# Kernel optimization log

Hardware: AMD Instinct MI355X
Metric: run time of the kernel (lower is better)

The kernel has to match this reference:

```python
import math
import jax, jax.numpy as jnp
from jax import lax

D_MODEL = 2048
BATCH = 4
SEQ = 2048
DEPTH = 2
DEC_BATCH = 128
DEC_SEQ = 4

N_EVEN = (DEPTH + 1) // 2
N_ODD = DEPTH // 2
PLE_DIM = 256
D_FF = 4 * D_MODEL
CONV_W = 4
CHUNK = 64
LN_EPS = 1e-5
RMS_EPS = 1e-6
DN_ALPHA = (2 * DEPTH) ** 0.25
DN_BETA = (8 * DEPTH) ** -0.25

A_HEADS = D_MODEL // 256
A_DK = 128
A_DV = 128
A_QK = A_HEADS * A_DK
A_V = A_HEADS * A_DV
LRU_W = D_MODEL // 2
B_BLOCKS = 8
B_BW = LRU_W // B_BLOCKS
LRU_C = 8.0
CONV_CH = 2 * A_QK + A_V + LRU_W
PROJ_E = CONV_CH + A_V + LRU_W + 2 * A_HEADS
MIX_E = A_V + LRU_W
C_HEADS = D_MODEL // 256
C_DK = 128
C_DV = 256
C_QK = C_HEADS * C_DK
C_V = C_HEADS * C_DV
PROJ_O = 2 * C_QK + 2 * C_V + 2 * C_HEADS


F32 = jnp.float32


def layer_norm(x, g, b):
    xf = x.astype(F32)
    mu = jnp.mean(xf, -1, keepdims=True)
    var = jnp.mean(jnp.square(xf - mu), -1, keepdims=True)
    return ((xf - mu) * lax.rsqrt(var + LN_EPS) * g.astype(F32) + b.astype(F32)).astype(x.dtype)


def rms_norm(x, w):
    xf = x.astype(F32)
    return xf * lax.rsqrt(jnp.mean(xf * xf, -1, keepdims=True) + RMS_EPS) * w.astype(F32)


def l2_normalize(x):
    xf = x.astype(F32)
    return xf * lax.rsqrt(jnp.sum(xf * xf, -1, keepdims=True) + 1e-6)


def causal_conv(u, buf, w, b):
    T = u.shape[1]
    full = jnp.concatenate([buf.astype(u.dtype), u], axis=1)
    out = sum(full[:, j:j + T] * w[j] for j in range(CONV_W)) + b
    return out, full[:, T:]


def to_chunks(x, L):
    B, T, H = x.shape[:3]
    x = x.reshape((B, T // L, L, H) + x.shape[3:])
    return jnp.moveaxis(x, (1, 3), (0, 2))


def from_chunks(x):
    x = jnp.moveaxis(x, (0, 2), (1, 3))
    B, NC, L, H = x.shape[:4]
    return x.reshape((B, NC * L, H) + x.shape[4:])


def gated_delta_rule(q, k, v, g, beta, s0, L):
    qc, kc, vc = (to_chunks(t.astype(F32), L) for t in (q, k, v))
    gc = jnp.cumsum(to_chunks(g.astype(F32), L), axis=-1)
    bc = to_chunks(beta.astype(F32), L)
    idx = jnp.arange(L)
    tril = idx[:, None] >= idx[None, :]
    decay = jnp.exp(jnp.where(tril, gc[..., :, None] - gc[..., None, :], -jnp.inf))
    kb = kc * bc[..., None]
    m_strict = jnp.where(idx[:, None] > idx[None, :],
                         jnp.einsum('nbhid,nbhjd->nbhij', kb, kc) * decay, 0.0)
    eye = jnp.eye(L, dtype=F32)
    t_inv = lax.linalg.triangular_solve(eye + m_strict, jnp.broadcast_to(eye, m_strict.shape),
                                        left_side=True, lower=True)
    u = jnp.einsum('nbhij,nbhjd->nbhid', t_inv, vc * bc[..., None])
    w = jnp.einsum('nbhij,nbhjd->nbhid', t_inv, kb * jnp.exp(gc)[..., None])
    qk = jnp.einsum('nbhid,nbhjd->nbhij', qc, kc) * decay

    def step(s, xs):
        q_i, k_i, u_i, w_i, qk_i, g_i = xs
        v_new = u_i - jnp.einsum('bhik,bhkv->bhiv', w_i, s)
        o = (jnp.einsum('bhik,bhkv->bhiv', q_i * jnp.exp(g_i)[..., None], s)
             + jnp.einsum('bhij,bhjv->bhiv', qk_i, v_new))
        g_last = g_i[..., -1:]
        s = (s * jnp.exp(g_last)[..., None]
             + jnp.einsum('bhik,bhiv->bhkv', k_i * jnp.exp(g_last - g_i)[..., None], v_new))
        return s, o

    s_fin, o = lax.scan(step, s0.astype(F32), (qc, kc, u, w, qk, gc))
    return from_chunks(o), s_fin


def rg_lru(x, r_pre, i_pre, lam, h0):
    log_a = -LRU_C * jax.nn.sigmoid(r_pre.astype(F32)) * jax.nn.softplus(-lam.astype(F32))
    a = jnp.exp(log_a)
    bx = jnp.sqrt(-jnp.expm1(2.0 * log_a)) * jax.nn.sigmoid(i_pre.astype(F32)) * x.astype(F32)
    bx = bx.at[:, 0].add(a[:, 0] * h0.astype(F32))

    def combine(left, right):
        a1, b1 = left
        a2, b2 = right
        return a1 * a2, a2 * b1 + b2

    _, h = lax.associative_scan(combine, (a, bx), axis=1)
    return h, h[:, -1]


def mlstm_chunked(q, k, v, ig, fg, c0, n0, m0, L):
    qc, kc, vc = (to_chunks(t.astype(F32), L) for t in (q, k, v))
    igc = to_chunks(ig.astype(F32), L)
    bcum = jnp.cumsum(jax.nn.log_sigmoid(to_chunks(fg.astype(F32), L)), axis=-1)
    idx = jnp.arange(L)
    tril = idx[:, None] >= idx[None, :]
    d_intra = jnp.where(tril, bcum[..., :, None] - bcum[..., None, :] + igc[..., None, :], -jnp.inf)
    g_end = bcum[..., -1:] - bcum + igc
    qk = jnp.einsum('nbhtk,nbhsk->nbhts', qc, kc)

    def step(carry, xs):
        c, n, m = carry
        q_i, k_i, v_i, b_i, d_i, ge_i, qk_i = xs
        inter = b_i + m[..., None]
        m_t = jnp.maximum(inter, jnp.max(d_i, -1))
        e = jnp.exp(inter - m_t)
        s = qk_i * jnp.exp(d_i - m_t[..., None])
        num = (e[..., None] * jnp.einsum('bhtk,bhvk->bhtv', q_i, c)
               + jnp.einsum('bhts,bhsv->bhtv', s, v_i))
        den = e * jnp.einsum('bhtk,bhk->bht', q_i, n) + jnp.sum(s, -1)
        h = num / jnp.maximum(jnp.abs(den), jnp.exp(-m_t))[..., None]
        b_last = b_i[..., -1]
        m_new = jnp.maximum(b_last + m, jnp.max(ge_i, -1))
        sc = jnp.exp(b_last + m - m_new)
        w_s = jnp.exp(ge_i - m_new[..., None])
        c = sc[..., None, None] * c + jnp.einsum('bhs,bhsv,bhsk->bhvk', w_s, v_i, k_i)
        n = sc[..., None] * n + jnp.einsum('bhs,bhsk->bhk', w_s, k_i)
        return (c, n, m_new), h

    (c, n, m), h = lax.scan(step, (c0.astype(F32), n0.astype(F32), m0.astype(F32)),
                            (qc, kc, vc, bcum, d_intra, g_end, qk))
    return from_chunks(h), c, n, m


def delta_lru_mixer(x, conv_buf, s_delta, h_lru, w_in, w_conv, b_conv, a_log, dt_bias, norm_w,
                    w_r, b_r, w_i, b_i, lam, w_out, L):
    B, T, _ = x.shape
    proj = x @ w_in
    s1 = CONV_CH
    s2 = s1 + A_V
    s3 = s2 + LRU_W
    s4 = s3 + A_HEADS
    conv_in, z, gate, a_pre, b_pre = jnp.split(proj, [s1, s2, s3, s4], axis=-1)
    conv_out, conv_new = causal_conv(conv_in, conv_buf, w_conv, b_conv)
    q, k, v, xr = jnp.split(conv_out, [A_QK, 2 * A_QK, 2 * A_QK + A_V], axis=-1)
    q = l2_normalize(jax.nn.silu(q).reshape(B, T, A_HEADS, A_DK)) * (A_DK ** -0.5)
    k = l2_normalize(jax.nn.silu(k).reshape(B, T, A_HEADS, A_DK))
    v = jax.nn.silu(v).reshape(B, T, A_HEADS, A_DV)
    g = -jnp.exp(a_log.astype(F32)) * jax.nn.softplus(a_pre.astype(F32) + dt_bias.astype(F32))
    beta = jax.nn.sigmoid(b_pre.astype(F32))
    o, s_new = gated_delta_rule(q, k, v, g, beta, s_delta, L)
    y_a = (rms_norm(o, norm_w) * jax.nn.silu(z.reshape(B, T, A_HEADS, A_DV).astype(F32))).reshape(B, T, A_V)
    xb = xr.reshape(B, T, B_BLOCKS, B_BW)
    r_pre = jnp.einsum('btnc,ncd->btnd', xb, w_r).reshape(B, T, LRU_W) + b_r
    i_pre = jnp.einsum('btnc,ncd->btnd', xb, w_i).reshape(B, T, LRU_W) + b_i
    h, h_last = rg_lru(xr, r_pre, i_pre, lam, h_lru)
    y_b = h * jax.nn.gelu(gate.astype(F32))
    y = jnp.concatenate([y_a, y_b], axis=-1).astype(x.dtype) @ w_out
    return y, conv_new, s_new, h_last


def mlstm_mixer(x, c0, n0, m0, w_in, b_ig, b_fg, norm_w, w_out, L):
    B, T, _ = x.shape
    proj = x @ w_in
    cuts = [C_QK, 2 * C_QK, 2 * C_QK + C_V, 2 * C_QK + 2 * C_V, 2 * C_QK + 2 * C_V + C_HEADS]
    q, k, v, o_pre, ig, fg = jnp.split(proj, cuts, axis=-1)
    q = q.reshape(B, T, C_HEADS, C_DK)
    k = k.reshape(B, T, C_HEADS, C_DK) * (C_DK ** -0.5)
    v = v.reshape(B, T, C_HEADS, C_DV)
    ig = ig.astype(F32) + b_ig.astype(F32)
    fg = fg.astype(F32) + b_fg.astype(F32)
    h, c, n, m = mlstm_chunked(q, k, v, ig, fg, c0, n0, m0, L)
    y = rms_norm(h, norm_w.reshape(C_HEADS, C_DV)) * jax.nn.sigmoid(o_pre.reshape(B, T, C_HEADS, C_DV).astype(F32))
    y = y.reshape(B, T, C_V).astype(x.dtype) @ w_out
    return y, c, n, m


def run_trunk(x, p, conv, delta, lru, mc, mn, mm, W):
    T = x.shape[1]
    L = math.gcd(T, CHUNK)
    conv_o, delta_o, lru_o, mc_o, mn_o, mm_o = [], [], [], [], [], []
    for layer in range(DEPTH):
        j = layer // 2
        if layer % 2 == 0:
            mix, cb, sd, hl = delta_lru_mixer(
                x, conv[j], delta[j], lru[j], W['w_in_e'][j], W['w_conv_e'][j], W['b_conv_e'][j],
                W['a_log_e'][j], W['dt_bias_e'][j], W['delta_norm_e'][j], W['lru_wr_e'][j],
                W['lru_br_e'][j], W['lru_wi_e'][j], W['lru_bi_e'][j], W['lru_lambda_e'][j],
                W['w_out_e'][j], L)
            conv_o.append(cb)
            delta_o.append(sd)
            lru_o.append(hl)
        else:
            mix, c, n, m = mlstm_mixer(
                x, mc[j], mn[j], mm[j], W['w_in_o'][j], W['b_ig_o'][j], W['b_fg_o'][j],
                W['mlstm_norm_o'][j], W['w_out_o'][j], L)
            mc_o.append(c)
            mn_o.append(n)
            mm_o.append(m)
        h = layer_norm(DN_ALPHA * x + mix.astype(x.dtype), W['ln1_g'][layer], W['ln1_b'][layer])
        ff = jnp.square(jax.nn.relu(h @ W['w_up'][layer])) @ W['w_down'][layer]
        h = layer_norm(DN_ALPHA * h + ff, W['ln2_g'][layer], W['ln2_b'][layer])
        gate = jax.nn.sigmoid((h @ W['w_ple_gate'][layer]).astype(F32))
        x = (h.astype(F32) + gate * (p[layer] @ W['w_ple'][layer]).astype(F32)).astype(x.dtype)
    return (x, jnp.stack(conv_o), jnp.stack(delta_o), jnp.stack(lru_o),
            jnp.stack(mc_o), jnp.stack(mn_o), jnp.stack(mm_o))


def setup_inputs(seed: int = 0) -> dict:
    key = jax.random.key(seed)
    ks = iter(jax.random.split(key, 48))

# ... rest of the reference not shown
```

## Files before the change

### kernel.hip

```cpp
#include <hip/hip_runtime.h>
#include <hip/hip_cooperative_groups.h>
#include <cstdio>
#include <cstdint>
namespace cg = cooperative_groups;

#ifndef PROBE_MASK
#define PROBE_MASK 0
#endif
#define PROBE_P (-1)
#define PROBE_SUB 0
#ifndef MK_N_LAUNCHES
#define MK_N_LAUNCHES 1
#endif

namespace pg8 {
#define PG8_LAS __attribute__((address_space(3)))
typedef unsigned short bf16_t;
typedef short bf16x8 __attribute__((ext_vector_type(8)));
typedef float f32x4 __attribute__((ext_vector_type(4)));
typedef unsigned u32x4 __attribute__((ext_vector_type(4)));
constexpr int BM = 256, BK = 64, HALF = 128, HTB = HALF * BK * 2, STAGE_BYTES = 8 * HTB, NXCD = 8, WGM = 8;

__host__ __device__ __forceinline__ int lds_byte(int r, int c) { const int st = (r >> 4) * 2 + (c >> 5), rr = r & 15, cc = c & 31, ob = rr * 64 + cc * 2; return st * 1024 + (ob ^ (((ob >> 9) & 1) << 5)); }
__host__ __device__ __forceinline__ void stage_rc(int b, int& R, int& C) { const int st = b / 1024, sb = b % 1024, swz = sb ^ (((sb >> 9) & 1) << 5); R = (st >> 1) * 16 + swz / 64; C = (st & 1) * 32 + (swz % 64) / 2; }
// ... 392 lines not shown
struct Args { const float* in[35]; float* out; unsigned char* ws; int ph_lo, ph_hi; };
typedef const __attribute__((address_space(4))) Args* ArgsP;
enum { I_XP = 0, I_XS, I_PP, I_PS, I_SCONV, I_SDELTA, I_SLRU, I_SMC, I_SMN, I_SMM, I_WINE, I_WCONV, I_BCONV, I_ALOG, I_DTB, I_DNORM, I_LWR, I_LBR, I_LWI, I_LBI, I_LLAM, I_WOUTE,
       I_WINO, I_BIG, I_BFG, I_MNORM, I_WOUTO, I_LN1G, I_LN1B, I_LN2G, I_LN2B, I_WUP, I_WDOWN, I_WPLE, I_WGATE };

struct TDesc { const float* W; bf16* WT; int K, N, Npad, item; };
__device__ __forceinline__ void t_load(const TDesc& d, int lane, f32x4 (&v)[8]) {
    const int nblk = d.Npad / 32, kb = d.item / nblk, nb = d.item % nblk, k0 = 64 * kb, n0 = 32 * nb;
    const int r = lane >> 3, c4 = lane & 7; const bool ok = (n0 + 4 * c4) < d.N;
#pragma unroll
    for (int i = 0; i < 8; ++i) v[i] = ok ? __builtin_nontemporal_load((const f32x4*)(d.W + (size_t)(k0 + 8 * i + r) * d.N + n0 + 4 * c4)) : (f32x4){0.f, 0.f, 0.f, 0.f};
}
__device__ __forceinline__ void t_finish(const TDesc& d, LAS float* scr, int lane, const f32x4 (&v)[8]) {
    const int nblk = d.Npad / 32, kb = d.item / nblk, nb = d.item % nblk, k0 = 64 * kb, n0 = 32 * nb;
    const int r = lane >> 3, c4 = lane & 7;
#pragma unroll
    for (int i = 0; i < 8; ++i) { LAS float* q = scr + (8 * i + r) * 33 + 4 * c4; q[0] = v[i].x; q[1] = v[i].y; q[2] = v[i].z; q[3] = v[i].w; }
    LDS_WAIT(); asm volatile("" ::: "memory");
    const int c = lane & 7;
#pragma unroll
    for (int j = 0; j < 4; ++j) { const int n = (lane >> 3) + 8 * j; const LAS float* s = scr + (8 * c) * 33 + n;
        v4u o; o.x = pk2(s[0 * 33], s[1 * 33]); o.y = pk2(s[2 * 33], s[3 * 33]); o.z = pk2(s[4 * 33], s[5 * 33]); o.w = pk2(s[6 * 33], s[7 * 33]);
        *(v4u*)(d.WT + (size_t)(n0 + n) * d.K + k0 + 8 * c) = o; }
    LDS_WAIT(); asm volatile("" ::: "memory");
}
__device__ __forceinline__ void p0_transpose_item(const float* W, int K, int N, int Npad, bf16* WT, LAS float* scr, int item, int lane) {
    const TDesc d{W, WT, K, N, Npad, item}; f32x4 v[8]; t_load(d, lane, v); t_finish(d, scr, lane, v);
}
__device__ __forceinline__ void row_to_bf16(const float* src, bf16* dst, int n, int lane) {
    for (int j = 0; j < n / 256; ++j) { const f32x4 v = *(const f32x4*)(src + j * 256 + lane * 4); v2u o; o.x = pk2(v.x, v.y); o.y = pk2(v.z, v.w); *(v2u*)(dst + j * 256 + lane * 4) = o; }
}

namespace cv { constexpr int I_IN = (D / 64) * (NPROJ_PAD / 32), I_SQ = (D / 64) * (D / 32), I_UP = (D / 64) * (FF / 32), I_DN = (FF / 64) * (D / 32), I_PL = (PLE / 64) * (D / 32);
               constexpr int N_FIRST = I_IN + 128, N_REST = I_IN + 2 * I_SQ + 2 * I_UP + 2 * I_DN + 2 * I_PL + 2 * I_SQ; }
__device__ __forceinline__ void convert_first_item(ArgsP a, LAS float* scr, int r, int lane) {
    unsigned char* ws = a->ws;
    if (r < cv::I_IN) { p0_transpose_item(a->in[I_WINE], D, NPROJ, NPROJ_PAD, (bf16*)(ws + WS_WINE), scr, r, lane); return; } r -= cv::I_IN;
    { const int mat = r / 64, blk = (r / 8) & 7; p0_transpose_item(a->in[mat == 0 ? I_LWR : I_LWI] + (size_t)blk * 16384, 128, 128, 128, (bf16*)(ws + WS_LRUW) + (size_t)(mat * 8 + blk) * 16384, scr, r % 8, lane); }
}
__device__ __forceinline__ TDesc decode_rest(ArgsP a, int r) {
    using namespace cv; unsigned char* ws = a->ws;
    if (r < I_SQ) return TDesc{a->in[I_WOUTE], (bf16*)(ws + WS_WOUTE), D, D, D, r}; r -= I_SQ;
    if (r < I_UP) return TDesc{a->in[I_WUP], (bf16*)(ws + WS_WUP), D, FF, FF, r}; r -= I_UP;
    if (r < I_DN) return TDesc{a->in[I_WDOWN], (bf16*)(ws + WS_WDOWN), FF, D, D, r}; r -= I_DN;
    if (r < I_PL) return TDesc{a->in[I_WPLE], (bf16*)(ws + WS_WPLE), PLE, D, D, r}; r -= I_PL;
    if (r < I_SQ) return TDesc{a->in[I_WGATE], (bf16*)(ws + WS_WGATE), D, D, D, r}; r -= I_SQ;
    if (r < I_IN) return TDesc{a->in[I_WINO], (bf16*)(ws + WS_WINO), D, NPROJ, NPROJ_PAD, r}; r -= I_IN;
    if (r < I_SQ) return TDesc{a->in[I_WOUTO], (bf16*)(ws + WS_WOUTO), D, D, D, r}; r -= I_SQ;
    if (r < I_UP) return TDesc{a->in[I_WUP] + (size_t)D * FF, (bf16*)(ws + WS_WUP) + (size_t)D * FF, D, FF, FF, r}; r -= I_UP;
    if (r < I_DN) return TDesc{a->in[I_WDOWN] + (size_t)D * FF, (bf16*)(ws + WS_WDOWN) + (size_t)D * FF, FF, D, D, r}; r -= I_DN;
    if (r < I_PL) return TDesc{a->in[I_WPLE] + (size_t)PLE * D, (bf16*)(ws + WS_WPLE) + (size_t)PLE * D, PLE, D, D, r}; r -= I_PL;
    return TDesc{a->in[I_WGATE] + (size_t)D * D, (bf16*)(ws + WS_WGATE) + (size_t)D * D, D, D, D, r};
}
__device__ __forceinline__ void phase_convert(ArgsP a, LAS unsigned char* lds, int gw, int NGW, int wave, int lane) {
    unsigned char* ws = a->ws;
    LAS float* scr = (LAS float*)(lds + wave * 16384);
    for (int it = gw; it < cv::N_FIRST; it += NGW) convert_first_item(a, scr, it, lane);
    bf16* xb = (bf16*)(ws + WS_XB);
    for (int m = gw; m < M; m += NGW) {
        const float* src = m < MP ? a->in[I_XP] + (size_t)m * D : a->in[I_XS] + (size_t)(m - MP) * D;
        row_to_bf16(src, xb + (size_t)m * D, D, lane);
    }
    bf16* pb = (bf16*)(ws + WS_PB);
    for (int r = gw; r < 2 * M; r += NGW) {
        const int l = r / M, m = r % M;
        const float* src = m < MP ? a->in[I_PP] + ((size_t)l * MP + m) * PLE : a->in[I_PS] + ((size_t)l * MS + (m - MP)) * PLE;
        row_to_bf16(src, pb + (size_t)r * PLE, PLE, lane);
    }
}

__device__ __forceinline__ float conv_in(const bf16* proj, int row0, int tq, int ch, const float* cstate) {
    if (tq >= 0) return bf2f(proj[(size_t)(row0 + tq) * NPROJ_PAD + ch]);
    return cstate ? cstate[(3 + tq) * 4096 + ch] : 0.f;
}
__device__ __forceinline__ float conv4(const bf16* proj, int row0, int t, int ch, const float* cstate, const float* wconv, const float* bconv) {
    float acc = bconv[ch];
#pragma unroll
    for (int j = 0; j < 4; ++j) acc += wconv[j * 4096 + ch] * conv_in(proj, row0, t - 3 + j, ch, cstate);
    return acc;
}

__device__ __forceinline__ void delta_rec_item(ArgsP a, LAS unsigned char* lds, int row0, int T, int h, const float* cstate, const float* S0, float* Sout, const int tid) {
    const int lane = tid & 63, wave = tid >> 6, c = tid & 127, r = tid >> 7;
    const bf16* proj = (const bf16*)(a->ws + WS_PROJ); const float* gates = (const float*)(a->ws + WS_GATES); bf16* mix = (bf16*)(a->ws + WS_MIX);
    const float* wconv = a->in[I_WCONV]; const float* bconv = a->in[I_BCONV];
// ... 221 lines not shown
        o0.x = pk2(sh[0], sh[1]); o0.y = pk2(sh[2], sh[3]); o0.z = pk2(sh[4], sh[5]); o0.w = pk2(sh[6], sh[7]); o1.x = pk2(sh[8], sh[9]); o1.y = pk2(sh[10], sh[11]); o1.z = pk2(sh[12], sh[13]); o1.w = pk2(sh[14], sh[15]);
        *(v4u*)hl = o0; *(v4u*)(hl + 8) = o1;
        o0.x = pk2(sp[0], sp[1]); o0.y = pk2(sp[2], sp[3]); o0.z = pk2(sp[4], sp[5]); o0.w = pk2(sp[6], sp[7]); o1.x = pk2(sp[8], sp[9]); o1.y = pk2(sp[10], sp[11]); o1.z = pk2(sp[12], sp[13]); o1.w = pk2(sp[14], sp[15]);
        *(v4u*)pp = o0; *(v4u*)(pp + 8) = o1;
    }
    __syncthreads();
}
__device__ __forceinline__ void lru_out_item(ArgsP a, LAS unsigned char* lds, int item, const int tid) {
    const int c = item & 31, n = (item >> 5) & 7, b = item >> 8;
    unsigned char* ws = a->ws;
    LAS float* carry = (LAS float*)lds;
    if (tid < 128) { float cr = 0.f; const float* e = (const float*)(ws + WS_LRU_END) + (size_t)(item - c) * 256;
        for (int k = 0; k < c; ++k) cr = e[k * 256 + 128 + tid] + e[k * 256 + tid] * cr;
        carry[tid] = cr; }
    __syncthreads();
    const int t = tid >> 3, sub = tid & 7, d0 = sub * 16, row = b * TP + 64 * c + t;
    const bf16* hl = (const bf16*)(ws + WS_LRU_HL) + ((size_t)item * 64 + t) * 128 + d0; const bf16* pp = (const bf16*)(ws + WS_LRU_P) + ((size_t)item * 64 + t) * 128 + d0;
    const bf16* gp = (const bf16*)(ws + WS_PROJ) + (size_t)row * NPROJ_PAD + 5120 + n * 128 + d0;
    const v4u h0 = *(const v4u*)hl, h1 = *(const v4u*)(hl + 8), p0 = *(const v4u*)pp, p1 = *(const v4u*)(pp + 8), g0 = *(const v4u*)gp, g1 = *(const v4u*)(gp + 8);
    const unsigned hu[8] = {h0.x, h0.y, h0.z, h0.w, h1.x, h1.y, h1.z, h1.w}, pu[8] = {p0.x, p0.y, p0.z, p0.w, p1.x, p1.y, p1.z, p1.w}, gu[8] = {g0.x, g0.y, g0.z, g0.w, g1.x, g1.y, g1.z, g1.w};
    float hv[16]; unsigned ou[8];
#pragma unroll
    for (int i = 0; i < 8; ++i) { hv[2 * i] = bflo(hu[i]) + bflo(pu[i]) * carry[d0 + 2 * i]; hv[2 * i + 1] = bfhi(hu[i]) + bfhi(pu[i]) * carry[d0 + 2 * i + 1];
        ou[i] = pk2(hv[2 * i] * gelu_tanh(bflo(gu[i])), hv[2 * i + 1] * gelu_tanh(bfhi(gu[i]))); }
    bf16* mp = (bf16*)(ws + WS_MIX) + (size_t)row * D + 1024 + n * 128 + d0;
    *(v4u*)mp = (v4u){ou[0], ou[1], ou[2], ou[3]}; *(v4u*)(mp + 8) = (v4u){ou[4], ou[5], ou[6], ou[7]};
    if (c == 31 && t == 63) { float* o = a->out + O_LRUP + (size_t)b * 1024 + n * 128 + d0;
#pragma unroll
        for (int i = 0; i < 4; ++i) *(f32x4*)(o + 4 * i) = (f32x4){hv[4 * i], hv[4 * i + 1], hv[4 * i + 2], hv[4 * i + 3]}; }
    __syncthreads();
}


__device__ __forceinline__ void conv16_prompt(const bf16* proj, const float* wconv, const float* bconv, int b, int tseq, int ch0, float (&x)[16]) {
#pragma unroll
    for (int i = 0; i < 4; ++i) { const f32x4 bb = *(const f32x4*)(bconv + ch0 + 4 * i); x[4 * i] = bb.x; x[4 * i + 1] = bb.y; x[4 * i + 2] = bb.z; x[4 * i + 3] = bb.w; }
#pragma unroll
    for (int j = 0; j < 4; ++j) { const int tt = tseq - 3 + j;
        if (tt >= 0) { const bf16* pr = proj + (size_t)(b * TP + tt) * NPROJ_PAD + ch0; const v4u u0 = *(const v4u*)pr, u1 = *(const v4u*)(pr + 8);
            const unsigned uu[8] = {u0.x, u0.y, u0.z, u0.w, u1.x, u1.y, u1.z, u1.w};
#pragma unroll
            for (int i = 0; i < 4; ++i) { const f32x4 ww = *(const f32x4*)(wconv + j * 4096 + ch0 + 4 * i);
                x[4 * i] += ww.x * bflo(uu[2 * i]); x[4 * i + 1] += ww.y * bfhi(uu[2 * i]); x[4 * i + 2] += ww.z * bflo(uu[2 * i + 1]); x[4 * i + 3] += ww.w * bfhi(uu[2 * i + 1]); } } }
}
__device__ __forceinline__ void st16_bf16(LAS bf16* p, const float (&x)[16]) {
    v4u o0, o1; o0.x = pk2(x[0], x[1]); o0.y = pk2(x[2], x[3]); o0.z = pk2(x[4], x[5]); o0.w = pk2(x[6], x[7]); o1.x = pk2(x[8], x[9]); o1.y = pk2(x[10], x[11]); o1.z = pk2(x[12], x[13]); o1.w = pk2(x[14], x[15]);
    *(LAS v4u*)p = o0; *(LAS v4u*)(p + 8) = o1;
}
__device__ __forceinline__ v2u pack4(const f32x4 v) { v2u o; o.x = pk2(v.x, v.y); o.y = pk2(v.z, v.w); return o; }
__device__ __forceinline__ bf16x8 zero8() { return (bf16x8){0, 0, 0, 0, 0, 0, 0, 0}; }

__device__ __forceinline__ void delta_prep_item(ArgsP a, LAS unsigned char* lds, int item, const int tid) {
    const int c = item & 31, h = (item >> 5) & 7, b = item >> 8;
    const int lane = tid & 63, w = __builtin_amdgcn_readfirstlane(tid >> 6), fr = lane & 15, fq = lane >> 4;
    unsigned char* ws = a->ws;
    const bf16* proj = (const bf16*)(ws + WS_PROJ);
    LAS bf16* Kn = (LAS bf16*)lds;
    LAS bf16* Qn = (LAS bf16*)(lds + 17408);
    LAS bf16* KdT = (LAS bf16*)(lds + 34816);
    LAS bf16* RX = (LAS bf16*)(lds + 53248);
    LAS bf16* Mm = (LAS bf16*)(lds + 90112);
    LAS bf16* QKd = (LAS bf16*)(lds + 99328);
    LAS bf16* Td = (LAS bf16*)(lds + 108544);
    LAS bf16* RT = (LAS bf16*)(lds + 111616) + w * 768;
    LAS float* gl = (LAS float*)(lds + 123904);
    LAS float* gcs = gl + 64;
    LAS float* bet = gcs + 64;
    const int t = tid >> 3, sub = tid & 7;
    {
        if (sub == 0) { const float* gt = (const float*)(ws + WS_GATES) + (size_t)(b * TP + 64 * c + t) * 16;
            gl[t] = -fexp(a->in[I_ALOG][h]) * softplusf(gt[h] + a->in[I_DTB][h]); bet[t] = sigm(gt[8 + h]); }
        __syncthreads();
        if (w == 0) { float v = gl[lane];
#pragma unroll
            for (int o = 1; o < 64; o <<= 1) { const float u = __shfl_up(v, o); if (lane >= o) v += u; }
            gcs[lane] = v; }
// ... 153 lines not shown
        const float d = ((const float*)(ws + WS_DD))[item];
        bf16x8* sout = (bf16x8*)(ws + WS_DS) + ((size_t)item * 8 + s) * 4 * 64 + lane;
#pragma unroll
        for (int ks = 0; ks < 4; ++ks) sout[ks * 64] = Sb[ks];
        const v2u* bin = (const v2u*)(ws + WS_DB) + ((size_t)item * 8 + s) * 8 * 64 + lane;
#pragma unroll
        for (int rb = 0; rb < 8; ++rb) { const v2u bc = bin[rb * 64]; S[rb].x = d * S[rb].x + bflo(bc.x); S[rb].y = d * S[rb].y + bfhi(bc.x); S[rb].z = d * S[rb].z + bflo(bc.y); S[rb].w = d * S[rb].w + bfhi(bc.y); }
        const bf16x8* gnext = gbase + (size_t)(c + 1 < 32 ? c + 1 : c) * 2048;
#pragma unroll
        for (int rb = 0; rb < 8; ++rb) {
#pragma unroll
            for (int ks = 0; ks < 4; ++ks) S[rb] = MFMA32(G[rb][ks], Sb[ks], S[rb]);
#pragma unroll
            for (int ks = 0; ks < 4; ++ks) G[rb][ks] = gnext[(rb * 4 + ks) * 64];
        }
#pragma unroll
        for (int ks = 0; ks < 4; ++ks) { const v2u lo = pack4(S[2 * ks]), hi = pack4(S[2 * ks + 1]); const v4u u = (v4u){lo.x, lo.y, hi.x, hi.y}; Sb[ks] = __builtin_bit_cast(bf16x8, u); }
    }
    f32x4* so = (f32x4*)(ws + WS_DF) + ((size_t)(chain * 8 + s) * 8) * 64 + lane;
#pragma unroll
    for (int rb = 0; rb < 8; ++rb) so[rb * 64] = S[rb];
}

__device__ __forceinline__ void delta_out_wave(ArgsP a, int item, int tb, const int lane) {
    unsigned char* ws = a->ws;
    const int c = item & 31, h = (item >> 5) & 7, b = item >> 8, fr = lane & 15, fq = lane >> 4;
    bf16x8 qf[4];
    const bf16x8* qin = (const bf16x8*)(ws + WS_DQ) + ((size_t)item * 4 + tb) * 4 * 64 + lane;
#pragma unroll
    for (int ks = 0; ks < 4; ++ks) qf[ks] = qin[ks * 64];
    const v2u* oin = (const v2u*)(ws + WS_DO) + ((size_t)item * 4 + tb) * 8 * 64 + lane;
    const bf16x8* sin = (const bf16x8*)(ws + WS_DS) + (size_t)item * 8 * 4 * 64 + lane;
    f32x4 o[8]; float ss = 0.f;
#pragma unroll
    for (int s = 0; s < 8; ++s) { const v2u ol = oin[s * 64]; o[s] = (f32x4){bflo(ol.x), bfhi(ol.x), bflo(ol.y), bfhi(ol.y)};
#pragma unroll
        for (int ks = 0; ks < 4; ++ks) o[s] = MFMA32(sin[(s * 4 + ks) * 64], qf[ks], o[s]);
        ss += (o[s].x * o[s].x + o[s].y * o[s].y) + (o[s].z * o[s].z + o[s].w * o[s].w); }
    ss += __shfl_xor(ss, 16); ss += __shfl_xor(ss, 32);
    const float rstd = rsqrtf(ss * (1.f / 128.f) + RMS_EPS);
    const int row = b * TP + 64 * c + 16 * tb + fr;
    const bf16* zp = (const bf16*)(ws + WS_PROJ) + (size_t)row * NPROJ_PAD + 4096 + h * 128 + 4 * fq;
    bf16* mp = (bf16*)(ws + WS_MIX) + (size_t)row * D + h * 128 + 4 * fq;
    const float* nw = a->in[I_DNORM] + 4 * fq;
#pragma unroll
    for (int s = 0; s < 8; ++s) { const v2u z = *(const v2u*)(zp + 16 * s); const f32x4 n4 = *(const f32x4*)(nw + 16 * s);
        f32x4 y; y.x = o[s].x * rstd * n4.x * siluf(bflo(z.x)); y.y = o[s].y * rstd * n4.y * siluf(bfhi(z.x)); y.z = o[s].z * rstd * n4.z * siluf(bflo(z.y)); y.w = o[s].w * rstd * n4.w * siluf(bfhi(z.y));
        *(v2u*)(mp + 16 * s) = pack4(y); }
}


__device__ __forceinline__ float wave_incl_sum(float v, int lane) {
#pragma unroll
    for (int o = 1; o < 64; o <<= 1) { const float u = __shfl_up(v, o); if (lane >= o) v += u; }
    return v;
}
__device__ __forceinline__ float wave_incl_max(float v, int lane) {
#pragma unroll
    for (int o = 1; o < 64; o <<= 1) { const float u = __shfl_up(v, o); if (lane >= o) v = fmaxf(v, u); }
    return v;
}
__device__ __forceinline__ float wave_max(float v) {
#pragma unroll
    for (int o = 1; o < 64; o <<= 1) v = fmaxf(v, __shfl_xor(v, o));
    return v;
}
__device__ __forceinline__ void mlstm_scan_item(ArgsP a, LAS unsigned char* lds, int chain, int vs, const int tid) {
    const int lane = tid & 63, w = __builtin_amdgcn_readfirstlane(tid >> 6), fr = lane & 15, fq = lane >> 4;
    const int b = chain >> 3, h = chain & 7, row0 = b * TP;
    unsigned char* ws = a->ws;
    const bf16* proj = (const bf16*)(ws + WS_PROJ); const float* gates = (const float*)(ws + WS_GATES);
    LAS bf16* KT = (LAS bf16*)lds;
    LAS bf16* VT = (LAS bf16*)(lds + 36864);
    LAS float* wls = (LAS float*)(lds + 46080);
    const float big = a->in[I_BIG][h], bfg = a->in[I_BFG][h];
    const bf16* kptr = proj + (size_t)(row0 + lane) * NPROJ_PAD + 1024 + h * 128 + 16 * w;
    const bf16* vptr = proj + (size_t)(row0 + lane) * NPROJ_PAD + 2048 + h * 256 + 32 * vs + 8 * (w & 3);
    const float* gptr = gates + (size_t)(row0 + lane) * 16 + h;
    f32x4 acc[2]; acc[0] = (f32x4){0.f, 0.f, 0.f, 0.f}; acc[1] = acc[0];
// ... 212 lines not shown
            mix[(size_t)row * D + h * 256 + vi] = (bf16)f2bf(hv[i] * rstd * nw[vi] * sigm(op)); } }
    __syncthreads();
}

__device__ __forceinline__ void phase_mixer_even(ArgsP a, LAS unsigned char* lds, int vcu, int G, const int tid) {
#pragma unroll 1
    for (int r = 0; r < 1 + (PROBE_SUB & 1); ++r)
#pragma unroll 1
    for (int it = vcu; it < 1024; it += G) delta_prep_item(a, lds, it, tid);
#pragma unroll 1
    for (int r = 0; r < 1 + ((PROBE_SUB >> 1) & 1); ++r)
#pragma unroll 1
    for (int it = vcu; it < 1024; it += G) lru_prep_item(a, lds, it, tid);
#pragma unroll 1
    for (int r = 0; r < 1 + ((PROBE_SUB >> 2) & 1); ++r)
#pragma unroll 1
    for (int j = vcu; j < 1024; j += G) { const int b = j >> 3, hn = j & 7; delta_rec_item(a, lds, MP + b * TS, TS, hn, a->in[I_SCONV] + (size_t)b * 3 * 4096, a->in[I_SDELTA] + (size_t)j * 16384, a->out + O_DELTAS + (size_t)j * 16384, tid); }
#pragma unroll 1
    for (int r = 0; r < 1 + ((PROBE_SUB >> 3) & 1); ++r)
#pragma unroll 1
    for (int j = vcu; j < 1024; j += G) { const int b = j >> 3, hn = j & 7; lru_rec_item(a, lds, MP + b * TS, TS, hn, a->in[I_SCONV] + (size_t)b * 3 * 4096, a->in[I_SLRU] + (size_t)b * 1024, a->out + O_LRUS + (size_t)b * 1024, tid); }
    const bf16* proj = (const bf16*)(a->ws + WS_PROJ);
    const int nconv = (BP + BS) * 3 * 4096;
    for (int i = vcu * NTHR + tid; i < nconv; i += G * NTHR) {
        const int ch = i & 4095, rj = i >> 12, j = rj % 3, b = rj / 3;
        if (b < BP) a->out[O_CONVP + (size_t)(b * 3 + j) * 4096 + ch] = bf2f(proj[(size_t)(b * TP + TP - 3 + j) * NPROJ_PAD + ch]);
        else { const int bs = b - BP; a->out[O_CONVS + (size_t)(bs * 3 + j) * 4096 + ch] = bf2f(proj[(size_t)(MP + bs * TS + 1 + j) * NPROJ_PAD + ch]); }
    }
}
__device__ __forceinline__ void phase_mixer_even_b(ArgsP a, LAS unsigned char* lds, int vcu, int G, const int tid) {
    const int w = __builtin_amdgcn_readfirstlane(tid >> 6);
    if (w == 0) { for (int it = vcu; it < 256; it += G) delta_scan_wave(a, it >> 3, it & 7, tid & 63); }
    else { LAS float* scr = (LAS float*)(lds + w * 16384);
        const int lane = tid & 63, stride = G * 7; int it = vcu * 7 + (w - 1);
        TDesc dA, dB; f32x4 vA[8], vB[8];
        if (it < cv::N_REST) { dA = decode_rest(a, it); t_load(dA, lane, vA);
#pragma unroll 1
            for (;;) {
                const int itB = it + stride; const bool hasB = itB < cv::N_REST;
                if (hasB) { dB = decode_rest(a, itB); t_load(dB, lane, vB); }
                t_finish(dA, scr, lane, vA);
                if (!hasB) break;
                it = itB + stride; const bool hasA = it < cv::N_REST;
                if (hasA) { dA = decode_rest(a, it); t_load(dA, lane, vA); }
                t_finish(dB, scr, lane, vB);
                if (!hasA) break;
            } } }
}
__device__ __forceinline__ void phase_mixer_even_c(ArgsP a, LAS unsigned char* lds, int vcu, int G, const int tid) {
    const int w = tid >> 6;
#pragma unroll 1
    for (int it = vcu; it < 512; it += G) delta_out_wave(a, 2 * it + (w >> 2), w & 3, tid & 63);
#pragma unroll 1
    for (int it = vcu; it < 1024; it += G) lru_out_item(a, lds, it, tid);
    for (int chain = vcu; chain < 32; chain += G) {
        const float* src = (const float*)(a->ws + WS_DF) + (size_t)chain * 16384; float* dst = a->out + O_DELTAP + (size_t)chain * 16384;
        for (int e = tid; e < 16384; e += NTHR) { const int dk = e >> 7, dv = e & 127;
            dst[e] = src[((((dv >> 4) * 8 + (dk >> 4)) * 64 + ((dk >> 2) & 3) * 16 + (dv & 15)) << 2) + (dk & 3)]; }
    }
}
__device__ __forceinline__ void phase_mixer_odd(ArgsP a, LAS unsigned char* lds, int vcu, int G, const int tid) {
#pragma unroll 1
    for (int r = 0; r < 1 + ((PROBE_SUB >> 4) & 1); ++r)
#pragma unroll 1
    for (int it = vcu; it < 256; it += G) mlstm_scan_item(a, lds, it >> 3, it & 7, tid);
#pragma unroll 1
    for (int r = 0; r < 1 + ((PROBE_SUB >> 5) & 1); ++r)
    {
        f32x4 cA[2][4][2], cB[2][4][2]; int j = vcu;
        if (j < 1024) { mlstm_sample_load(a, j, tid, cA);
#pragma unroll 1
            for (;;) {
                const int jB = j + G; const bool hasB = jB < 1024;
                if (hasB) mlstm_sample_load(a, jB, tid, cB);
                mlstm_sample_item(a, lds, j, tid, cA);
                if (!hasB) break;
                j = jB + G; const bool hasA = j < 1024;
                if (hasA) mlstm_sample_load(a, j, tid, cA);
                mlstm_sample_item(a, lds, jB, tid, cB);
                if (!hasA) break;
// ... 91 lines not shown
      if (PROBE_MASK) { const int L_ = p <= 11 ? 0 : 1; const int q_ = p == 0 ? -1 : (L_ == 0 ? p - 1 : (p - 12 < 3 ? p - 12 : p - 11));
        int grp; if (p == 0) grp = 0; else if (q_ == OP_INPROJ || q_ == OP_UP) grp = 1; else if (q_ == OP_OUTPROJ || q_ == OP_DOWN || q_ == OP_GATE) grp = 2; else if (q_ == OP_LN1 || q_ == OP_LN2 || q_ == OP_COMBINE) grp = 3; else grp = (L_ == 0) ? 4 : 5;
        if ((PROBE_MASK >> grp) & 1) nrep = 2; }
      if (p == PROBE_P) nrep = 2;
#pragma unroll 1
      for (int rep = 0; rep < nrep; ++rep) {
        int pp = p; asm volatile("" : "+s"(pp));
        int wvs = wv0; asm volatile("" : "+s"(wvs));
        unsigned ones = ~0u; asm volatile("" : "+s"(ones));
        int tid = (wvs << 6) | (int)__builtin_amdgcn_mbcnt_hi(ones, __builtin_amdgcn_mbcnt_lo(ones, 0u)); asm volatile("" : "+v"(tid));
        int bx = blockIdx.x; asm volatile("" : "+s"(bx));
        int G = gridDim.x; asm volatile("" : "+s"(G));
        ArgsP a = kp; asm volatile("" : "+s"(a));
#define MK_VCU ((G % 8 == 0) ? (bx % 8) * (G / 8) + bx / 8 : bx)
#define MK_WAVE (__builtin_amdgcn_readfirstlane(tid >> 6))
#define MK_GW (MK_VCU * NWAVES + MK_WAVE)
#define MK_NGW (G * NWAVES)
#define MK_LANE (tid & 63)
        unsigned char* ws = a->ws;
        if (pp == 0) {
phase_convert(a, lds, MK_GW, MK_NGW, MK_WAVE, MK_LANE); }
        else {
            const int L = pp <= 11 ? 0 : 1; const int q = L == 0 ? pp - 1 : (pp - 12 < 3 ? pp - 12 : pp - 11);
            bf16* xb = (bf16*)(ws + WS_XB); bf16* mixb = (bf16*)(ws + WS_MIX); bf16* hb = (bf16*)(ws + WS_H); bf16* h2b = (bf16*)(ws + WS_H2); bf16* pwb = (bf16*)(ws + WS_PW);
            bf16* projb = (bf16*)(ws + WS_PROJ); bf16* upb = (bf16*)(ws + WS_PROJ);
            bf16* vbb = (bf16*)(ws + WS_PART0); float* stb = (float*)(ws + WS_PART0 + 34 * MiB); float* part1 = (float*)(ws + WS_PART1); float* gatesb = (float*)(ws + WS_GATES);
            if (q == OP_MIXA) { if (L == 0) phase_mixer_even(a, lds, MK_VCU, G, tid); else phase_mixer_odd(a, lds, MK_VCU, G, tid); }
            else if (q == OP_MIXB) { if (L == 0) phase_mixer_even_b(a, lds, MK_VCU, G, tid); else phase_mixer_odd_b(a, lds, MK_VCU, G, tid); }
            else if (q == OP_MIXC) { phase_mixer_even_c(a, lds, MK_VCU, G, tid); }
            else if (q == OP_LN1) phase_ln(vbb, stb, part1, xb, a->in[I_LN1G] + L * D, a->in[I_LN1B] + L * D, hb, lds, MK_VCU, G, tid);
            else if (q == OP_LN2) phase_ln(vbb, stb, part1, hb, a->in[I_LN2G] + L * D, a->in[I_LN2B] + L * D, h2b, lds, MK_VCU, G, tid);
            else if (q == OP_COMBINE) phase_combine(part1, h2b, pwb, xb, L == 1 ? a->out + O_Y : nullptr, MK_VCU, G, tid);
            else {
                for (int sub = 0; sub < (q == OP_OUTPROJ ? 2 : 1); ++sub) {
                    const bf16* A; const bf16* Bt; int N, K, kind; void* out = nullptr; float* gp = nullptr; const bf16* resid = nullptr; int corder = bx;
                    if (q == OP_INPROJ) { A = xb; Bt = (const bf16*)(ws + (L == 0 ? WS_WINE : WS_WINO)); N = NPROJ_PAD; K = D; kind = GK_BF16; out = projb; gp = gatesb; }
                    else if (q == OP_OUTPROJ && sub == 0) { A = mixb; Bt = (const bf16*)(ws + (L == 0 ? WS_WOUTE : WS_WOUTO)); N = D; K = D; kind = GK_LN; resid = xb; }
                    else if (q == OP_OUTPROJ) { A = (const bf16*)(ws + WS_PB) + (size_t)L * M * PLE; Bt = (const bf16*)(ws + WS_WPLE) + (size_t)L * PLE * D; N = D; K = PLE; kind = GK_BF16; out = pwb; corder = (bx + 128) % G; }
                    else if (q == OP_UP) { A = hb; Bt = (const bf16*)(ws + WS_WUP) + (size_t)L * D * FF; N = FF; K = D; kind = GK_SQRELU; out = upb; }
                    else if (q == OP_DOWN) { A = upb; Bt = (const bf16*)(ws + WS_WDOWN) + (size_t)L * D * FF; N = D; K = FF; kind = GK_LN; resid = hb; }
                    else { A = h2b; Bt = (const bf16*)(ws + WS_WGATE) + (size_t)L * D * D; N = D; K = D; kind = GK_COMB; }
                    pg8::Gemm g{A, Bt, M, N, K};
                    if (kind == GK_LN) { pg8::MainSplit SK; SK.init(K, MK_VCU); pg8::EpiLnStat E{vbb, stb, resid, part1, N, M, DN_ALPHA}; pg8::gemm_phase<pg8::EpiLnStat, pg8::MainSplit, true, true>(lds, g, SK, E, tid); }
                    else if (kind == GK_COMB) { pg8::MainSplit SK; SK.init(K, MK_VCU); pg8::EpiCombine E{h2b, pwb, xb, L == 1 ? a->out + O_Y : nullptr, part1, N}; pg8::gemm_phase<pg8::EpiCombine, pg8::MainSplit, true, true>(lds, g, SK, E, tid); }
                    else if (kind == GK_BF16) { pg8::StaticOrder S; S.init(M, N, K, G, corder); pg8::EpiBf16<0> E{(bf16*)out, N, gp, 24}; pg8::gemm_phase<pg8::EpiBf16<0>, pg8::StaticOrder, true, true>(lds, g, S, E, tid); }
                    else { pg8::StaticOrder S; S.init(M, N, K, G, corder); pg8::EpiBf16<1> E{(bf16*)out, N, nullptr, -1}; pg8::gemm_phase<pg8::EpiBf16<1>, pg8::StaticOrder, true, true>(lds, g, S, E, tid); }
                }
            }
        }
#if MK_N_LAUNCHES == 1
        if (p + 1 < hi || rep + 1 < nrep) xcd_barrier(bar);
#endif
      }
      asm volatile("s_add_i32 %0, %0, 1" : "+s"(p) : : "scc");
    }
}

extern "C" void kernel_launch(void* const* d_in, const int* in_sizes, int n_in, void* d_out, int out_size, void* d_ws, size_t ws_size, hipStream_t stream) {
    static int grid = 0;
    if (grid == 0) {
        if (n_in != 35 || (size_t)out_size != O_END || ws_size < WS_END) { fprintf(stderr, "kernel_launch: unexpected shapes: n_in %d out %d (want %zu) ws %zu (want %zu)\n", n_in, out_size, (size_t)O_END, ws_size, (size_t)WS_END); grid = -1; return; }
        int dev = 0, cus = 0, per_cu = 0;
        hipGetDevice(&dev); hipDeviceGetAttribute(&cus, hipDeviceAttributeMultiprocessorCount, dev);
        if (hipFuncSetAttribute((const void*)mk_fwd, hipFuncAttributeMaxDynamicSharedMemorySize, LDS_BYTES) != hipSuccess) { fprintf(stderr, "kernel_launch: hipFuncSetAttribute failed\n"); grid = -1; return; }
        if (hipOccupancyMaxActiveBlocksPerMultiprocessor(&per_cu, (const void*)mk_fwd, NTHR, LDS_BYTES) != hipSuccess || per_cu < 1) { fprintf(stderr, "kernel_launch: occupancy query says %d\n", per_cu); per_cu = 1; }
        (void)hipGetLastError();
        if (cus != 256) { fprintf(stderr, "kernel_launch: built for a 256-CU device (N = 2048 GEMM schedule), got %d\n", cus); grid = -1; return; }
        grid = cus * 1;
    }
    if (grid < 0) return;
    Args a{};
    for (int i = 0; i < 35; ++i) a.in[i] = (const float*)d_in[i];
    a.out = (float*)d_out; a.ws = (unsigned char*)d_ws;
#if MK_N_LAUNCHES == 1
    hipMemsetAsync((char*)d_ws + WS_CTL, 0, 1 * MiB, stream);
    a.ph_lo = 0; a.ph_hi = N_PHASES;
    hipLaunchKernelGGL(mk_fwd, dim3(grid), dim3(NTHR), LDS_BYTES, stream, a);
#else
    for (int p = 0; p < N_PHASES; ++p) {
// ... 6 lines not shown
```

Baseline: 2.683 ms.

## Spread weight conversion into idle CUs during GEMM phases and move PLE GEMM earlier

Weight transposition/conversion to bf16 is split into ranges and reordered so each range is converted by workgroups left idle by the tail of the in-projection and up-projection GEMMs. The PLE projection GEMM moves from the out-projection phase to the in-projection phase, where it runs on the otherwise idle workgroups. The first-layer PLE weights are converted in the initial convert pass. Separately, the delta output and conv loads are restructured to issue their global loads earlier. This adds ordering dependencies between conversion ranges and later GEMM phases, and the fixed range constants depend on the grid size.

```diff
diff --git a/kernel.hip b/kernel.hip
--- a/kernel.hip
+++ b/kernel.hip
@@ -448,25 +448,47 @@
 }
 
 namespace cv { constexpr int I_IN = (D / 64) * (NPROJ_PAD / 32), I_SQ = (D / 64) * (D / 32), I_UP = (D / 64) * (FF / 32), I_DN = (FF / 64) * (D / 32), I_PL = (PLE / 64) * (D / 32);
-               constexpr int N_FIRST = I_IN + 128, N_REST = I_IN + 2 * I_SQ + 2 * I_UP + 2 * I_DN + 2 * I_PL + 2 * I_SQ; }
+               constexpr int N_FIRST = I_IN + I_PL + 128, N_REST = I_IN + 2 * I_SQ + 2 * I_UP + 2 * I_DN + I_PL + 2 * I_SQ;
+               constexpr int R_IN0 = 6200;
+               constexpr int R_G1 = I_SQ + I_UP + I_SQ + I_IN + I_SQ + I_PL + I_SQ;
+               constexpr int R_IN1 = R_G1 + I_UP;
+               constexpr int R_SCAN = R_IN1 - 6200;
+               constexpr int R_UP0 = R_IN1 + I_DN;
+               static_assert(R_UP0 + I_DN == N_REST && R_SCAN > R_G1 && R_SCAN > R_IN0, "conversion ranges"); }
 __device__ __forceinline__ void convert_first_item(ArgsP a, LAS float* scr, int r, int lane) {
     unsigned char* ws = a->ws;
     if (r < cv::I_IN) { p0_transpose_item(a->in[I_WINE], D, NPROJ, NPROJ_PAD, (bf16*)(ws + WS_WINE), scr, r, lane); return; } r -= cv::I_IN;
+    if (r < cv::I_PL) { p0_transpose_item(a->in[I_WPLE], PLE, D, D, (bf16*)(ws + WS_WPLE), scr, r, lane); return; } r -= cv::I_PL;
     { const int mat = r / 64, blk = (r / 8) & 7; p0_transpose_item(a->in[mat == 0 ? I_LWR : I_LWI] + (size_t)blk * 16384, 128, 128, 128, (bf16*)(ws + WS_LRUW) + (size_t)(mat * 8 + blk) * 16384, scr, r % 8, lane); }
 }
 __device__ __forceinline__ TDesc decode_rest(ArgsP a, int r) {
     using namespace cv; unsigned char* ws = a->ws;
     if (r < I_SQ) return TDesc{a->in[I_WOUTE], (bf16*)(ws + WS_WOUTE), D, D, D, r}; r -= I_SQ;
     if (r < I_UP) return TDesc{a->in[I_WUP], (bf16*)(ws + WS_WUP), D, FF, FF, r}; r -= I_UP;
-    if (r < I_DN) return TDesc{a->in[I_WDOWN], (bf16*)(ws + WS_WDOWN), FF, D, D, r}; r -= I_DN;
-    if (r < I_PL) return TDesc{a->in[I_WPLE], (bf16*)(ws + WS_WPLE), PLE, D, D, r}; r -= I_PL;
     if (r < I_SQ) return TDesc{a->in[I_WGATE], (bf16*)(ws + WS_WGATE), D, D, D, r}; r -= I_SQ;
     if (r < I_IN) return TDesc{a->in[I_WINO], (bf16*)(ws + WS_WINO), D, NPROJ, NPROJ_PAD, r}; r -= I_IN;
     if (r < I_SQ) return TDesc{a->in[I_WOUTO], (bf16*)(ws + WS_WOUTO), D, D, D, r}; r -= I_SQ;
+    if (r < I_PL) return TDesc{a->in[I_WPLE] + (size_t)PLE * D, (bf16*)(ws + WS_WPLE) + (size_t)PLE * D, PLE, D, D, r}; r -= I_PL;
+    if (r < I_SQ) return TDesc{a->in[I_WGATE] + (size_t)D * D, (bf16*)(ws + WS_WGATE) + (size_t)D * D, D, D, D, r}; r -= I_SQ;
     if (r < I_UP) return TDesc{a->in[I_WUP] + (size_t)D * FF, (bf16*)(ws + WS_WUP) + (size_t)D * FF, D, FF, FF, r}; r -= I_UP;
-    if (r < I_DN) return TDesc{a->in[I_WDOWN] + (size_t)D * FF, (bf16*)(ws + WS_WDOWN) + (size_t)D * FF, FF, D, D, r}; r -= I_DN;
-    if (r < I_PL) return TDesc{a->in[I_WPLE] + (size_t)PLE * D, (bf16*)(ws + WS_WPLE) + (size_t)PLE * D, PLE, D, D, r}; r -= I_PL;
-    return TDesc{a->in[I_WGATE] + (size_t)D * D, (bf16*)(ws + WS_WGATE) + (size_t)D * D, D, D, D, r};
+    if (r < I_DN) return TDesc{a->in[I_WDOWN], (bf16*)(ws + WS_WDOWN), FF, D, D, r}; r -= I_DN;
+    return TDesc{a->in[I_WDOWN] + (size_t)D * FF, (bf16*)(ws + WS_WDOWN) + (size_t)D * FF, FF, D, D, r};
+}
+__device__ __forceinline__ void convert_range(ArgsP a, LAS float* scr, int first, int last, int widx, int nw, int lane) {
+    int it = first + widx;
+    TDesc dA, dB; f32x4 vA[8], vB[8];
+    if (it < last) { dA = decode_rest(a, it); t_load(dA, lane, vA);
+#pragma unroll 1
+        for (;;) {
+            const int itB = it + nw; const bool hasB = itB < last;
+            if (hasB) { dB = decode_rest(a, itB); t_load(dB, lane, vB); }
+            t_finish(dA, scr, lane, vA);
+            if (!hasB) break;
+            it = itB + nw; const bool hasA = it < last;
+            if (hasA) { dA = decode_rest(a, it); t_load(dA, lane, vA); }
+            t_finish(dB, scr, lane, vB);
+            if (!hasA) break;
+        } }
 }
 __device__ __forceinline__ void phase_convert(ArgsP a, LAS unsigned char* lds, int gw, int NGW, int wave, int lane) {
     unsigned char* ws = a->ws;
@@ -754,16 +776,23 @@
 }
 
 
+__device__ __forceinline__ void conv16_load(const bf16* proj, int b, int tseq, int ch0, v4u (&u)[8]) {
+#pragma unroll
+    for (int j = 0; j < 4; ++j) { const int tt = tseq - 3 + j;
+        if (tt >= 0) { const bf16* pr = proj + (size_t)(b * TP + tt) * NPROJ_PAD + ch0; u[2 * j] = *(const v4u*)pr; u[2 * j + 1] = *(const v4u*)(pr + 8); }
+        else { u[2 * j] = (v4u){0u, 0u, 0u, 0u}; u[2 * j + 1] = (v4u){0u, 0u, 0u, 0u}; } }
+}
+__device__ __forceinline__ void conv16_compute(const v4u (&u)[8], const float* wconv, const float* bconv, int ch0, float (&x)[16]) {
+#pragma unroll
+    for (int i = 0; i < 4; ++i) { const f32x4 bb = *(const f32x4*)(bconv + ch0 + 4 * i); x[4 * i] = bb.x; x[4 * i + 1] = bb.y; x[4 * i + 2] = bb.z; x[4 * i + 3] = bb.w; }
+#pragma unroll
+    for (int j = 0; j < 4; ++j) { const unsigned uu[8] = {u[2 * j].x, u[2 * j].y, u[2 * j].z, u[2 * j].w, u[2 * j + 1].x, u[2 * j + 1].y, u[2 * j + 1].z, u[2 * j + 1].w};
+#pragma unroll
+        for (int i = 0; i < 4; ++i) { const f32x4 ww = *(const f32x4*)(wconv + j * 4096 + ch0 + 4 * i);
+            x[4 * i] += ww.x * bflo(uu[2 * i]); x[4 * i + 1] += ww.y * bfhi(uu[2 * i]); x[4 * i + 2] += ww.z * bflo(uu[2 * i + 1]); x[4 * i + 3] += ww.w * bfhi(uu[2 * i + 1]); } }
+}
 __device__ __forceinline__ void conv16_prompt(const bf16* proj, const float* wconv, const float* bconv, int b, int tseq, int ch0, float (&x)[16]) {
-#pragma unroll
-    for (int i = 0; i < 4; ++i) { const f32x4 bb = *(const f32x4*)(bconv + ch0 + 4 * i); x[4 * i] = bb.x; x[4 * i + 1] = bb.y; x[4 * i + 2] = bb.z; x[4 * i + 3] = bb.w; }
-#pragma unroll
-    for (int j = 0; j < 4; ++j) { const int tt = tseq - 3 + j;
-        if (tt >= 0) { const bf16* pr = proj + (size_t)(b * TP + tt) * NPROJ_PAD + ch0; const v4u u0 = *(const v4u*)pr, u1 = *(const v4u*)(pr + 8);
-            const unsigned uu[8] = {u0.x, u0.y, u0.z, u0.w, u1.x, u1.y, u1.z, u1.w};
-#pragma unroll
-            for (int i = 0; i < 4; ++i) { const f32x4 ww = *(const f32x4*)(wconv + j * 4096 + ch0 + 4 * i);
-                x[4 * i] += ww.x * bflo(uu[2 * i]); x[4 * i + 1] += ww.y * bfhi(uu[2 * i]); x[4 * i + 2] += ww.z * bflo(uu[2 * i + 1]); x[4 * i + 3] += ww.w * bfhi(uu[2 * i + 1]); } } }
+    v4u u[8]; conv16_load(proj, b, tseq, ch0, u); conv16_compute(u, wconv, bconv, ch0, x);
 }
 __device__ __forceinline__ void st16_bf16(LAS bf16* p, const float (&x)[16]) {
     v4u o0, o1; o0.x = pk2(x[0], x[1]); o0.y = pk2(x[2], x[3]); o0.z = pk2(x[4], x[5]); o0.w = pk2(x[6], x[7]); o1.x = pk2(x[8], x[9]); o1.y = pk2(x[10], x[11]); o1.z = pk2(x[12], x[13]); o1.w = pk2(x[14], x[15]);
@@ -983,11 +1012,30 @@
     const v2u* oin = (const v2u*)(ws + WS_DO) + ((size_t)item * 4 + tb) * 8 * 64 + lane;
     const bf16x8* sin = (const bf16x8*)(ws + WS_DS) + (size_t)item * 8 * 4 * 64 + lane;
     f32x4 o[8]; float ss = 0.f;
-#pragma unroll
-    for (int s = 0; s < 8; ++s) { const v2u ol = oin[s * 64]; o[s] = (f32x4){bflo(ol.x), bfhi(ol.x), bflo(ol.y), bfhi(ol.y)};
-#pragma unroll
-        for (int ks = 0; ks < 4; ++ks) o[s] = MFMA32(sin[(s * 4 + ks) * 64], qf[ks], o[s]);
-        ss += (o[s].x * o[s].x + o[s].y * o[s].y) + (o[s].z * o[s].z + o[s].w * o[s].w); }
+    v2u olv[8]; bf16x8 sfr[4][4];
+#pragma unroll
+    for (int s = 0; s < 8; ++s) olv[s] = oin[s * 64];
+#pragma unroll
+    for (int s = 0; s < 4; ++s)
+#pragma unroll
+        for (int ks = 0; ks < 4; ++ks) sfr[s][ks] = sin[(s * 4 + ks) * 64];
+    const int row_ = b * TP + 64 * c + 16 * tb + fr;
+    v2u zv[8];
+#pragma unroll
+    for (int s = 0; s < 8; ++s) zv[s] = *(const v2u*)((const bf16*)(ws + WS_PROJ) + (size_t)row_ * NPROJ_PAD + 4096 + h * 128 + 4 * fq + 16 * s);
+#pragma unroll
+    for (int grp = 0; grp < 2; ++grp) {
+#pragma unroll
+        for (int s4 = 0; s4 < 4; ++s4) { const int s = 4 * grp + s4; const v2u ol = olv[s]; o[s] = (f32x4){bflo(ol.x), bfhi(ol.x), bflo(ol.y), bfhi(ol.y)};
+#pragma unroll
+            for (int ks = 0; ks < 4; ++ks) o[s] = MFMA32(sfr[s4][ks], qf[ks], o[s]);
+            ss += (o[s].x * o[s].x + o[s].y * o[s].y) + (o[s].z * o[s].z + o[s].w * o[s].w); }
+        if (grp == 0) {
+#pragma unroll
+            for (int s4 = 0; s4 < 4; ++s4)
+#pragma unroll
+                for (int ks = 0; ks < 4; ++ks) sfr[s4][ks] = sin[((4 + s4) * 4 + ks) * 64]; }
+    }
     ss += __shfl_xor(ss, 16); ss += __shfl_xor(ss, 32);
     const float rstd = rsqrtf(ss * (1.f / 128.f) + RMS_EPS);
     const int row = b * TP + 64 * c + 16 * tb + fr;
@@ -995,7 +1043,7 @@
     bf16* mp = (bf16*)(ws + WS_MIX) + (size_t)row * D + h * 128 + 4 * fq;
     const float* nw = a->in[I_DNORM] + 4 * fq;
 #pragma unroll
-    for (int s = 0; s < 8; ++s) { const v2u z = *(const v2u*)(zp + 16 * s); const f32x4 n4 = *(const f32x4*)(nw + 16 * s);
+    for (int s = 0; s < 8; ++s) { const v2u z = zv[s]; const f32x4 n4 = *(const f32x4*)(nw + 16 * s);
         f32x4 y; y.x = o[s].x * rstd * n4.x * siluf(bflo(z.x)); y.y = o[s].y * rstd * n4.y * siluf(bfhi(z.x)); y.z = o[s].z * rstd * n4.z * siluf(bflo(z.y)); y.w = o[s].w * rstd * n4.w * siluf(bfhi(z.y));
         *(v2u*)(mp + 16 * s) = pack4(y); }
 }
@@ -1274,20 +1322,7 @@
     const int w = __builtin_amdgcn_readfirstlane(tid >> 6);
     if (w == 0) { for (int it = vcu; it < 256; it += G) delta_scan_wave(a, it >> 3, it & 7, tid & 63); }
     else { LAS float* scr = (LAS float*)(lds + w * 16384);
-        const int lane = tid & 63, stride = G * 7; int it = vcu * 7 + (w - 1);
-        TDesc dA, dB; f32x4 vA[8], vB[8];
-        if (it < cv::N_REST) { dA = decode_rest(a, it); t_load(dA, lane, vA);
-#pragma unroll 1
-            for (;;) {
-                const int itB = it + stride; const bool hasB = itB < cv::N_REST;
-                if (hasB) { dB = decode_rest(a, itB); t_load(dB, lane, vB); }
-                t_finish(dA, scr, lane, vA);
-                if (!hasB) break;
-                it = itB + stride; const bool hasA = it < cv::N_REST;
-                if (hasA) { dA = decode_rest(a, it); t_load(dA, lane, vA); }
-                t_finish(dB, scr, lane, vB);
-                if (!hasA) break;
-            } } }
+        convert_range(a, scr, cv::R_IN0, cv::R_SCAN, vcu * 7 + (w - 1), G * 7, tid & 63); }
 }
 __device__ __forceinline__ void phase_mixer_even_c(ArgsP a, LAS unsigned char* lds, int vcu, int G, const int tid) {
     const int w = tid >> 6;
@@ -1445,19 +1480,26 @@
             else if (q == OP_LN2) phase_ln(vbb, stb, part1, hb, a->in[I_LN2G] + L * D, a->in[I_LN2B] + L * D, h2b, lds, MK_VCU, G, tid);
             else if (q == OP_COMBINE) phase_combine(part1, h2b, pwb, xb, L == 1 ? a->out + O_Y : nullptr, MK_VCU, G, tid);
             else {
-                for (int sub = 0; sub < (q == OP_OUTPROJ ? 2 : 1); ++sub) {
-                    const bf16* A; const bf16* Bt; int N, K, kind; void* out = nullptr; float* gp = nullptr; const bf16* resid = nullptr; int corder = bx;
-                    if (q == OP_INPROJ) { A = xb; Bt = (const bf16*)(ws + (L == 0 ? WS_WINE : WS_WINO)); N = NPROJ_PAD; K = D; kind = GK_BF16; out = projb; gp = gatesb; }
-                    else if (q == OP_OUTPROJ && sub == 0) { A = mixb; Bt = (const bf16*)(ws + (L == 0 ? WS_WOUTE : WS_WOUTO)); N = D; K = D; kind = GK_LN; resid = xb; }
-                    else if (q == OP_OUTPROJ) { A = (const bf16*)(ws + WS_PB) + (size_t)L * M * PLE; Bt = (const bf16*)(ws + WS_WPLE) + (size_t)L * PLE * D; N = D; K = PLE; kind = GK_BF16; out = pwb; corder = (bx + 128) % G; }
+                for (int sub = 0; sub < (q == OP_INPROJ ? 2 : 1); ++sub) {
+                    const bf16* A; const bf16* Bt; int N, K, kind; void* out = nullptr; float* gp = nullptr; const bf16* resid = nullptr; int corder = bx, gorder = G;
+                    const int busy_in = ((M / 256) * (NPROJ_PAD / 256)) % 256;
+                    if (q == OP_INPROJ && sub == 0) { A = xb; Bt = (const bf16*)(ws + (L == 0 ? WS_WINE : WS_WINO)); N = NPROJ_PAD; K = D; kind = GK_BF16; out = projb; gp = gatesb; }
+                    else if (q == OP_INPROJ) { A = (const bf16*)(ws + WS_PB) + (size_t)L * M * PLE; Bt = (const bf16*)(ws + WS_WPLE) + (size_t)L * PLE * D; N = D; K = PLE; kind = GK_BF16; out = pwb;
+                        gorder = G - busy_in; corder = (bx >= busy_in) ? bx - busy_in : 1 << 20; }
+                    else if (q == OP_OUTPROJ) { A = mixb; Bt = (const bf16*)(ws + (L == 0 ? WS_WOUTE : WS_WOUTO)); N = D; K = D; kind = GK_LN; resid = xb; }
                     else if (q == OP_UP) { A = hb; Bt = (const bf16*)(ws + WS_WUP) + (size_t)L * D * FF; N = FF; K = D; kind = GK_SQRELU; out = upb; }
                     else if (q == OP_DOWN) { A = upb; Bt = (const bf16*)(ws + WS_WDOWN) + (size_t)L * D * FF; N = D; K = FF; kind = GK_LN; resid = hb; }
                     else { A = h2b; Bt = (const bf16*)(ws + WS_WGATE) + (size_t)L * D * D; N = D; K = D; kind = GK_COMB; }
                     pg8::Gemm g{A, Bt, M, N, K};
                     if (kind == GK_LN) { pg8::MainSplit SK; SK.init(K, MK_VCU); pg8::EpiLnStat E{vbb, stb, resid, part1, N, M, DN_ALPHA}; pg8::gemm_phase<pg8::EpiLnStat, pg8::MainSplit, true, true>(lds, g, SK, E, tid); }
                     else if (kind == GK_COMB) { pg8::MainSplit SK; SK.init(K, MK_VCU); pg8::EpiCombine E{h2b, pwb, xb, L == 1 ? a->out + O_Y : nullptr, part1, N}; pg8::gemm_phase<pg8::EpiCombine, pg8::MainSplit, true, true>(lds, g, SK, E, tid); }
-                    else if (kind == GK_BF16) { pg8::StaticOrder S; S.init(M, N, K, G, corder); pg8::EpiBf16<0> E{(bf16*)out, N, gp, 24}; pg8::gemm_phase<pg8::EpiBf16<0>, pg8::StaticOrder, true, true>(lds, g, S, E, tid); }
-                    else { pg8::StaticOrder S; S.init(M, N, K, G, corder); pg8::EpiBf16<1> E{(bf16*)out, N, nullptr, -1}; pg8::gemm_phase<pg8::EpiBf16<1>, pg8::StaticOrder, true, true>(lds, g, S, E, tid); }
+                    else if (kind == GK_BF16) { pg8::StaticOrder S; S.init(M, N, K, gorder, corder); pg8::EpiBf16<0> E{(bf16*)out, N, gp, 24}; pg8::gemm_phase<pg8::EpiBf16<0>, pg8::StaticOrder, true, true>(lds, g, S, E, tid);}
+                    else { pg8::StaticOrder S; S.init(M, N, K, G, corder); pg8::EpiBf16<1> E{(bf16*)out, N, nullptr, -1}; pg8::gemm_phase<pg8::EpiBf16<1>, pg8::StaticOrder, true, true>(lds, g, S, E, tid);}
+                }
+                if (q == OP_INPROJ || q == OP_UP) {
+                    const int busy = (q == OP_INPROJ) ? ((M / 256) * (NPROJ_PAD / 256)) % 256 : ((M / 256) * (FF / 256)) % 256;
+                    const int first = (q == OP_INPROJ) ? (L == 0 ? 0 : cv::R_SCAN) : (L == 0 ? cv::R_IN1 : cv::R_UP0), last = (q == OP_INPROJ) ? (L == 0 ? cv::R_IN0 : cv::R_IN1) : (L == 0 ? cv::R_UP0 : cv::N_REST);
+                    if (G == 256 && bx >= busy) { const int w_ = MK_WAVE; convert_range(a, (LAS float*)(lds + w_ * 16384), first, last, (bx - busy) * NWAVES + w_, (G - busy) * NWAVES, MK_LANE); }
                 }
             }
         }
```

Measured after the change: 2.623 ms. -2.2%, faster.
